# Performance work log

Measured on AMD Instinct MI355X. Metric: run time of the kernel, lower is better.

## Reference

```python
import jax, jax.numpy as jnp
from jax import lax

D_MODEL = 1024
BATCH = 8
SEQ = 2048
DEPTH = 2

GRID_W = 64
CTX_LEN = 256
Q_BLOCK = 128
ROPE_THETA = 10000.0
EPS = 1e-6

GQA_HEADS = 8
GQA_KV_HEADS = 2
GQA_GROUP = GQA_HEADS // GQA_KV_HEADS
GQA_HEAD_DIM = 64
GQA_SCALE = GQA_HEAD_DIM ** -0.5
MLA_HEADS = 8
MLA_Q_RANK = 384
MLA_KV_RANK = 256
MLA_NOPE_DIM = 64
MLA_ROPE_DIM = 32
MLA_V_DIM = 64
MLA_SCALE = (MLA_NOPE_DIM + MLA_ROPE_DIM) ** -0.5
MLA_UQ_WIDTH = MLA_HEADS * (MLA_NOPE_DIM + MLA_ROPE_DIM)
MLA_UKV_WIDTH = MLA_HEADS * (MLA_NOPE_DIM + MLA_V_DIM)
FOURIER_GROUPS = 4
FOURIER_GROUP_DIM = 128
FOURIER_WIDTH = FOURIER_GROUPS * FOURIER_GROUP_DIM
N_BRANCH = 3
FFN_HIDDEN = -(-8 * D_MODEL // (3 * 256)) * 256

IN_WIDTHS = (
    GQA_HEADS * GQA_HEAD_DIM,
    GQA_KV_HEADS * GQA_HEAD_DIM,
    GQA_KV_HEADS * GQA_HEAD_DIM,
    MLA_Q_RANK,
    MLA_KV_RANK,
    MLA_ROPE_DIM,
    FOURIER_WIDTH,
    N_BRANCH * D_MODEL,
)
IN_WIDTH = sum(IN_WIDTHS)


def rms_norm(x, g):
    xf = x.astype(jnp.float32)
    y = xf * lax.rsqrt(jnp.mean(xf * xf, axis=-1, keepdims=True) + EPS)
    return (y * g.astype(jnp.float32)).astype(x.dtype)


def modulate(x, g, shift, scale):
    return rms_norm(x, g) * (1 + scale) + shift


def split_in(p):
    idx, acc = [], 0
    for w in IN_WIDTHS[:-1]:
        acc += w
        idx.append(acc)
    return jnp.split(p, idx, axis=-1)


def axial_rope_tables(rows, dim):
    row_id = jnp.repeat(jnp.arange(rows), GRID_W)
    col_id = jnp.tile(jnp.arange(GRID_W), rows)
    half = dim // 2
    freqs = ROPE_THETA ** (-jnp.arange(0, half, 2, dtype=jnp.float32) / half)

    def axis_angles(pos):
        ang = pos.astype(jnp.float32)[:, None] * freqs[None, :]
        return jnp.concatenate([ang, ang], axis=-1)

    ang = jnp.concatenate([axis_angles(row_id), axis_angles(col_id)], axis=-1)
    return jnp.cos(ang), jnp.sin(ang)


def apply_rope(x, cos, sin):
    dim = x.shape[-1]
    q = dim // 4
    xr = x.reshape(*x.shape[:-1], 2, 2, q)
    rot = jnp.concatenate([-xr[..., 1:2, :], xr[..., 0:1, :]], axis=-2).reshape(x.shape)
    out = x.astype(jnp.float32) * cos[None, :, None, :] + rot.astype(jnp.float32) * sin[None, :, None, :]
    return out.astype(x.dtype)


def attend(q, k, v, scale):
    B, N = q.shape[:2]
    nb = N // Q_BLOCK
    qb = jnp.moveaxis(q.reshape(B, nb, Q_BLOCK, *q.shape[2:]), 1, 0)

    def one_block(qblk):
        s = jnp.einsum('bqkgd,bmkd->bkgqm', qblk, k, preferred_element_type=jnp.float32) * scale
        p = jax.nn.softmax(s, axis=-1).astype(v.dtype)
        return jnp.einsum('bkgqm,bmke->bqkge', p, v)

    o = lax.map(one_block, qb)
    o = jnp.moveaxis(o, 0, 1)
    return o.reshape(B, N, -1)


def gqa_queries(pq, g_q, rope):
    B, N, _ = pq.shape
    q = rms_norm(pq.reshape(B, N, GQA_HEADS, GQA_HEAD_DIM), g_q)
    if rope is not None:
        q = apply_rope(q, *rope)
    return q.reshape(B, N, GQA_KV_HEADS, GQA_GROUP, GQA_HEAD_DIM)


def gqa_keys_values(pk, pv, g_k, rope):
    B, N, _ = pk.shape
    k = rms_norm(pk.reshape(B, N, GQA_KV_HEADS, GQA_HEAD_DIM), g_k)
    if rope is not None:
        k = apply_rope(k, *rope)
    v = pv.reshape(B, N, GQA_KV_HEADS, GQA_HEAD_DIM)
    return k, v


def mla_queries(pcq, g_cq, w_uq, g_qn, g_qr, rope):
    B, N, _ = pcq.shape
    q = (rms_norm(pcq, g_cq) @ w_uq).reshape(B, N, MLA_HEADS, MLA_NOPE_DIM + MLA_ROPE_DIM)
    qn = rms_norm(q[..., :MLA_NOPE_DIM], g_qn)
    qr = rms_norm(q[..., MLA_NOPE_DIM:], g_qr)
    if rope is not None:
        qr = apply_rope(qr, *rope)
    return jnp.concatenate([qn, qr], axis=-1)[:, :, :, None, :]


def mla_keys_values(pckv, pkr, g_ckv, w_ukv, g_kn, g_kr, rope):
    B, N, _ = pckv.shape
    kv = (rms_norm(pckv, g_ckv) @ w_ukv).reshape(B, N, MLA_HEADS, MLA_NOPE_DIM + MLA_V_DIM)
    kn = rms_norm(kv[..., :MLA_NOPE_DIM], g_kn)
    v = kv[..., MLA_NOPE_DIM:]
    kr = rms_norm(pkr, g_kr)[:, :, None, :]
    if rope is not None:
        kr = apply_rope(kr, *rope)
    k = jnp.concatenate([kn, jnp.broadcast_to(kr, (B, N, MLA_HEADS, MLA_ROPE_DIM))], axis=-1)
    return k, v


def fourier_mix(pf):
    B, N, _ = pf.shape
    f = pf.astype(jnp.float32).reshape(B, N, FOURIER_GROUPS, FOURIER_GROUP_DIM)
    f = jnp.fft.fft2(f, axes=(1, 3), norm="ortho").real
    return f.reshape(B, N, FOURIER_WIDTH).astype(pf.dtype)


def merge_branches(ya, yb, yc, pg, b_gate, w_br_a, w_br_b, w_br_c, w_out):
    B, N, _ = pg.shape
    g = jax.nn.sigmoid((pg + b_gate).astype(jnp.float32)).astype(ya.dtype)
    g = g.reshape(B, N, N_BRANCH, D_MODEL)
    m = g[:, :, 0] * (ya @ w_br_a) + g[:, :, 1] * (yb @ w_br_b) + g[:, :, 2] * (yc @ w_br_c)
    return m @ w_out


def swiglu(h, w_in, w_out):
    gate, up = jnp.split(h @ w_in, 2, axis=-1)
    return (jax.nn.silu(gate) * up) @ w_out


def setup_inputs(seed: int = 0) -> dict:
    key = jax.random.key(seed)
    ks = jax.random.split(key, 32)
    L, D = DEPTH, D_MODEL
    f32 = jnp.float32

    def w(k, shape, fan_in, gain=1.0):
        return jax.random.normal(k, shape, f32) * (gain * fan_in ** -0.5)

    def gain(k, shape):
        return 1.0 + 0.1 * jax.random.normal(k, shape, f32)

    def bias(k, shape):
        return 0.01 * jax.random.normal(k, shape, f32)

    return {
        "x": jax.random.normal(ks[0], (BATCH, SEQ, D), f32),
        "c": jax.random.normal(ks[1], (BATCH, D), f32),
        "ctx": jax.random.normal(ks[2], (BATCH, CTX_LEN, D), f32),
        "c_ctx": jax.random.normal(ks[3], (D,), f32),
        "w_mod": w(ks[4], (L, D, 6 * D), D, 0.5),
        "b_mod": bias(ks[5], (L, 6 * D)),
        "g_norm1": gain(ks[6], (L, D)),
        "g_norm2": gain(ks[7], (L, D)),
        "w_in": w(ks[8], (L, D, IN_WIDTH), D),
        "g_q_gqa": gain(ks[9], (L, GQA_HEAD_DIM)),
        "g_k_gqa": gain(ks[10], (L, GQA_HEAD_DIM)),
        "g_cq": gain(ks[11], (L, MLA_Q_RANK)),
        "g_ckv": gain(ks[12], (L, MLA_KV_RANK)),
        "w_uq": w(ks[13], (L, MLA_Q_RANK, MLA_UQ_WIDTH), MLA_Q_RANK),
        "w_ukv": w(ks[14], (L, MLA_KV_RANK, MLA_UKV_WIDTH), MLA_KV_RANK),
        "g_q_nope": gain(ks[15], (L, MLA_NOPE_DIM)),
        "g_k_nope": gain(ks[16], (L, MLA_NOPE_DIM)),
        "g_q_rope": gain(ks[17], (L, MLA_ROPE_DIM)),
        "g_k_rope": gain(ks[18], (L, MLA_ROPE_DIM)),
        "b_gate": bias(ks[19], (L, N_BRANCH * D)),
        "w_br_a": w(ks[20], (L, GQA_HEADS * GQA_HEAD_DIM, D), GQA_HEADS * GQA_HEAD_DIM),
        "w_br_b": w(ks[21], (L, MLA_HEADS * MLA_V_DIM, D), MLA_HEADS * MLA_V_DIM),
        "w_br_c": w(ks[22], (L, FOURIER_WIDTH, D), FOURIER_WIDTH),
        "w_out": w(ks[23], (L, D, D), D),
        "w_ffn_in": w(ks[24], (L, D, 2 * FFN_HIDDEN), D),
        "w_ffn_out": w(ks[25], (L, FFN_HIDDEN, D), FFN_HIDDEN),
    }


def reference(x, c, ctx, c_ctx, w_mod, b_mod, g_norm1, g_norm2, w_in, g_q_gqa, g_k_gqa,
              g_cq, g_ckv, w_uq, w_ukv, g_q_nope, g_k_nope, g_q_rope, g_k_rope, b_gate,
              w_br_a, w_br_b, w_br_c, w_out, w_ffn_in, w_ffn_out):
    B, N, D = x.shape
    ROWS = N // GRID_W
    rope_a = axial_rope_tables(ROWS, GQA_HEAD_DIM)
    rope_b = axial_rope_tables(ROWS, MLA_ROPE_DIM)
    silu_c = jax.nn.silu(c)
    silu_cc = jax.nn.silu(c_ctx)
    xc = ctx

    for l in range(DEPTH):
        last = l == DEPTH - 1
        mod = (silu_c @ w_mod[l] + b_mod[l])[:, None, :]
        mod_c = (silu_cc @ w_mod[l] + b_mod[l])[None, None, :]
        sh1, sc1, gt1, sh2, sc2, gt2 = jnp.split(mod, 6, axis=-1)
        csh1, csc1, cgt1, csh2, csc2, cgt2 = jnp.split(mod_c, 6, axis=-1)

        h = modulate(x, g_norm1[l], sh1, sc1)
        hc = modulate(xc, g_norm1[l], csh1, csc1)
        p_q, p_k, p_v, p_cq, p_ckv, p_kr, p_f, p_g = split_in(h @ w_in[l])
        c_q, c_k, c_v, c_cq, c_ckv, c_kr, c_f, c_g = split_in(hc @ w_in[l])

        kc_a, vc_a = gqa_keys_values(c_k, c_v, g_k_gqa[l], None)
        kc_b, vc_b = mla_keys_values(c_ckv, c_kr, g_ckv[l], w_ukv[l], g_k_nope[l], g_k_rope[l], None)

        q_a = gqa_queries(p_q, g_q_gqa[l], rope_a)
        k_a, v_a = gqa_keys_values(p_k, p_v, g_k_gqa[l], rope_a)
        ya = attend(q_a, jnp.concatenate([kc_a, k_a], axis=1),
                    jnp.concatenate([vc_a, v_a], axis=1), GQA_SCALE)
        q_b = mla_queries(p_cq, g_cq[l], w_uq[l], g_q_nope[l], g_q_rope[l], rope_b)
        k_b, v_b = mla_keys_values(p_ckv, p_kr, g_ckv[l], w_ukv[l], g_k_nope[l], g_k_rope[l], rope_b)
        yb = attend(q_b, jnp.concatenate([kc_b, k_b], axis=1),
                    jnp.concatenate([vc_b, v_b], axis=1), MLA_SCALE)
        yc = fourier_mix(p_f)

        x_new = x + gt1 * merge_branches(ya, yb, yc, p_g, b_gate[l], w_br_a[l], w_br_b[l],
                                         w_br_c[l], w_out[l])
        x_new = x_new + gt2 * swiglu(modulate(x_new, g_norm2[l], sh2, sc2), w_ffn_in[l], w_ffn_out[l])

        if not last:
            qc_a = gqa_queries(c_q, g_q_gqa[l], None)
            yca = attend(qc_a, kc_a, vc_a, GQA_SCALE)
            qc_b = mla_queries(c_cq, g_cq[l], w_uq[l], g_q_nope[l], g_q_rope[l], None)
            ycb = attend(qc_b, kc_b, vc_b, MLA_SCALE)
            ycc = fourier_mix(c_f)
            xc = xc + cgt1 * merge_branches(yca, ycb, ycc, c_g, b_gate[l], w_br_a[l], w_br_b[l],
                                            w_br_c[l], w_out[l])
            xc = xc + cgt2 * swiglu(modulate(xc, g_norm2[l], csh2, csc2), w_ffn_in[l], w_ffn_out[l])

        x = x_new

    return x
```

## Files before the change

kernel.hip:

```cpp
#include <hip/hip_runtime.h>
#include <hip/hip_cooperative_groups.h>
#include <cstdint>
#include <cstdio>
namespace cg = cooperative_groups;

#ifndef MK_MULTI
#define MK_MULTI 0
#endif

#define LAS __attribute__((address_space(3)))
typedef unsigned short bf16;
typedef short bf16x8 __attribute__((ext_vector_type(8)));
typedef short s16x4 __attribute__((ext_vector_type(4)));
typedef float f32x2 __attribute__((ext_vector_type(2)));
typedef float f32x4 __attribute__((ext_vector_type(4)));
typedef float f32x16 __attribute__((ext_vector_type(16)));
typedef unsigned u32x2 __attribute__((ext_vector_type(2)));
typedef unsigned u32x4 __attribute__((ext_vector_type(4)));
typedef __bf16 bf16x2_t __attribute__((ext_vector_type(2)));

constexpr int DM = 1024, NB = 8, SEQ = 2048, CTX = 256, NKEY = CTX + SEQ;
constexpr int ML = NB * SEQ, MC = NB * CTX, MT = ML + MC;
constexpr int INW = 5024, NINP = 5120;
constexpr int FFH = 2816;
// ... 35 lines not shown
constexpr size_t O_KB = O_VA + (size_t)NB * NKEY * 128 * 2;
constexpr size_t O_VB = O_KB + (size_t)NB * NKEY * 768 * 2;
constexpr size_t O_ZT1 = O_VB + (size_t)NB * NKEY * 512 * 2;
constexpr size_t O_END = O_ZT1 + 32 * MiB;
static_assert(O_END <= 256 * MiB, "d_ws map exceeds 256 MiB");
static_assert(O_WOUT + 2 * MiB <= O_XC, "W region");
static_assert(O_WFO + (size_t)1024 * 2816 * 2 <= O_G, "ffn weights overlay");
static_assert(O_G + (size_t)MT * 3072 * 2 <= O_END, "gates overlay");
static_assert(O_DFTC + 64 * KiB <= O_W, "dft region");
static_assert(O_STATCKV + (size_t)MT * 4 * 4 <= O_DN, "stats region");

__device__ __forceinline__ unsigned cvtpk(float lo, float hi) { f32x2 v = {lo, hi}; bf16x2_t b = __builtin_convertvector(v, bf16x2_t); return __builtin_bit_cast(unsigned, b); }
__device__ __forceinline__ u32x2 pk4(f32x4 v) { u32x2 r; r.x = cvtpk(v[0], v[1]); r.y = cvtpk(v[2], v[3]); return r; }
__device__ __forceinline__ float bf2f(unsigned short h) { return __uint_as_float((unsigned)h << 16); }
__device__ __forceinline__ f32x4 unpk4(u32x2 w) { f32x4 r; r[0] = __uint_as_float(w.x << 16); r[1] = __uint_as_float(w.x & 0xffff0000u); r[2] = __uint_as_float(w.y << 16); r[3] = __uint_as_float(w.y & 0xffff0000u); return r; }
__device__ __forceinline__ float wave_sum(float v) {
#pragma unroll
    for (int o = 1; o < 64; o <<= 1) v += __shfl_xor(v, o);
    return v;
}
__device__ __forceinline__ float fq_sum(float v) { v += __shfl_xor(v, 16); v += __shfl_xor(v, 32); return v; }
__device__ __forceinline__ float sigmoidf_(float x) { return __builtin_amdgcn_rcpf(1.0f + __expf(-x)); }

namespace pg8 {
constexpr int BM = 256, BK = 64, HALF = 128, HTB = HALF * BK * 2, STAGE_BYTES = 8 * HTB, NXCD = 8, WGM = 8;
__host__ __device__ __forceinline__ int lds_byte(int r, int c) { const int st = (r >> 4) * 2 + (c >> 5), rr = r & 15, cc = c & 31, ob = rr * 64 + cc * 2; return st * 1024 + (ob ^ (((ob >> 9) & 1) << 5)); }
__host__ __device__ __forceinline__ void stage_rc(int b, int& R, int& C) { const int st = b / 1024, sb = b % 1024, swz = sb ^ (((sb >> 9) & 1) << 5); R = (st >> 1) * 16 + swz / 64; C = (st & 1) * 32 + (swz % 64) / 2; }

struct Unit { int pm, pn, kb; const char* A; const char* B; };
struct Gemm { int lda, ldb, K; };
// ... 204 lines not shown
#pragma unroll
                    for (int bj = 0; bj < 2; ++bj)
#pragma unroll
                        for (int n = 0; n < 2; ++n) *(u32x2*)(dst + 32 * bj + 16 * n + 4 * fq) = pk4(o[bj][n]);
                }
            (void)isv;
        } else if (pn == 3 || pn == 5) {
            bf16* dstb = (pn == 3) ? CQ : CKV; const int ld = (pn == 3) ? 384 : 256;
            float* st = (pn == 3) ? stat_cq : stat_ckv; const int sld = (pn == 3) ? 8 : 4;
#pragma unroll
            for (int ai = 0; ai < 2; ++ai)
#pragma unroll
                for (int m = 0; m < 4; ++m) {
                    const size_t row = (size_t)u.pm * 256 + 128 * ai + 64 * wr + 16 * m + fr; float ss = 0.f;
#pragma unroll
                    for (int bj = 0; bj < 2; ++bj)
#pragma unroll
                        for (int n = 0; n < 2; ++n) { const f32x4 x = acc[ai][bj][m][n]; ss += (x[0] * x[0] + x[1] * x[1]) + (x[2] * x[2] + x[3] * x[3]);
                            *(u32x2*)(dstb + row * ld + 128 * bj + 32 * wc + 16 * n + 4 * fq) = pk4(x); }
                    ss = fq_sum(ss);
                    if (fq == 0) st[row * sld + wc] = ss;
                }
        } else if (pn == 4) {
            f32x4 gk0[2]; (void)gk0;
#pragma unroll
            for (int ai = 0; ai < 2; ++ai)
#pragma unroll
                for (int m = 0; m < 4; ++m) {
                    const int rt = 128 * ai + 64 * wr + 16 * m + fr; const size_t row = (size_t)u.pm * 256 + rt; float ss = 0.f;
#pragma unroll
                    for (int n = 0; n < 2; ++n) { const f32x4 x = acc[ai][0][m][n]; ss += (x[0] * x[0] + x[1] * x[1]) + (x[2] * x[2] + x[3] * x[3]);
                        *(u32x2*)(CQ + row * 384 + 256 + 32 * wc + 16 * n + 4 * fq) = pk4(x); }
                    ss = fq_sum(ss);
                    if (fq == 0) stat_cq[row * 8 + 4 + wc] = ss;
                    if (wc == 0) {
                        const int row_id = (ri.tok0 + 128 * ai + 64 * wr) >> 6, col_id = 16 * m + fr;
                        f32x4 a[2], o[2]; a[0] = acc[ai][1][m][0]; a[1] = acc[ai][1][m][1];
                        rope32(a, gkr, 1.0f, rope, row_id, col_id, ropeB, fq, o);
                        const size_t key = (size_t)ri.b * NKEY + (ri.ctx ? rt : 256 + ri.tok0 + rt);
                        bf16* dst = KB + key * 768 + 64 + 16 * (fq >> 1) + 4 * (fq & 1);
                        const u32x2 w0 = pk4(o[0]), w1 = pk4(o[1]);
#pragma unroll
                        for (int h = 0; h < 8; ++h) { *(u32x2*)(dst + h * 96) = w0; *(u32x2*)(dst + h * 96 + 8) = w1; }
                    }
                }
        } else if (pn < 8) {
#pragma unroll
            for (int ai = 0; ai < 2; ++ai)
#pragma unroll
                for (int m = 0; m < 4; ++m) {
                    const size_t row = (size_t)u.pm * 256 + 128 * ai + 64 * wr + 16 * m + fr;
#pragma unroll
                    for (int bj = 0; bj < 2; ++bj)
#pragma unroll
                        for (int n = 0; n < 2; ++n) *(u32x2*)(PF + row * 512 + (pn - 6) * 256 + 128 * bj + 32 * wc + 16 * n + 4 * fq) = pk4(acc[ai][bj][m][n]);
                }
        } else {
            const int c0 = (pn - 8) * 256 + 32 * wc + 4 * fq;
            f32x4 bv[2][2];
#pragma unroll
            for (int bj = 0; bj < 2; ++bj)
#pragma unroll
                for (int n = 0; n < 2; ++n) bv[bj][n] = *(const f32x4*)(bgate + c0 + 128 * bj + 16 * n);
#pragma unroll
            for (int ai = 0; ai < 2; ++ai)
#pragma unroll
                for (int m = 0; m < 4; ++m) {
                    const size_t row = (size_t)u.pm * 256 + 128 * ai + 64 * wr + 16 * m + fr;
#pragma unroll
                    for (int bj = 0; bj < 2; ++bj)
#pragma unroll
                        for (int n = 0; n < 2; ++n) { f32x4 x = acc[ai][bj][m][n] + bv[bj][n];
                            x[0] = sigmoidf_(x[0]); x[1] = sigmoidf_(x[1]); x[2] = sigmoidf_(x[2]); x[3] = sigmoidf_(x[3]);
                            *(u32x2*)(G + row * 3072 + c0 + 128 * bj + 16 * n) = pk4(x); }
                }
        }
        return false;
    }
};

struct EpiUq {
    bf16 *QBN, *QBR; const float *stat_cq, *gqn, *gqr, *ropeB;
    __device__ __forceinline__ bool operator()(Acc& acc, const Unit& u, int wr, int wc, int fr_, int fq_) const {
        int fr = fr_, fq = fq_; asm volatile("" : "+v"(fr), "+v"(fq));
        const RowInfo ri = row_info(u.pm); const bool rope = !ri.ctx;
        f32x4 g[2][2];
#pragma unroll
        for (int bj = 0; bj < 2; ++bj)
#pragma unroll
// ... 94 lines not shown
        for (int ai = 0; ai < 2; ++ai)
#pragma unroll
            for (int m = 0; m < 4; ++m) {
                const int ch = gch * 128 + 64 * wr + 16 * m + fr;
                bf16* dst = ZT + ((size_t)b * 512 + ch) * (2 * NP) + ai * NP + u.pn * 256;
#pragma unroll
                for (int bj = 0; bj < 2; ++bj)
#pragma unroll
                    for (int n = 0; n < 2; ++n) *(u32x2*)(dst + 128 * bj + 32 * wc + 16 * n + 4 * fq) = pk4(acc[ai][bj][m][n]);
            }
        return false;
    }
};

struct EpiMerge {
    const bf16* G; bf16* MB;
    __device__ __forceinline__ bool operator()(Acc& acc, const Unit& u, int wr, int wc, int fr_, int fq_) const {
        int fr = fr_, fq = fq_; asm volatile("" : "+v"(fr), "+v"(fq));
        const int kb = u.kb; const int c0 = u.pn * 256 + 32 * wc + 4 * fq;
#pragma unroll
        for (int ai = 0; ai < 2; ++ai)
#pragma unroll
            for (int m = 0; m < 4; ++m) {
                const size_t row = (size_t)u.pm * 256 + 128 * ai + 64 * wr + 16 * m + fr;
                const bf16* gp = G + row * 3072 + c0;
#pragma unroll
                for (int bj = 0; bj < 2; ++bj)
#pragma unroll
                    for (int n = 0; n < 2; ++n) {
                        const int co = 128 * bj + 16 * n;
                        if (kb < 2) { const f32x4 ga = unpk4(*(const u32x2*)(gp + kb * 1024 + co)), gb = unpk4(*(const u32x2*)(gp + (kb + 1) * 1024 + co));
                            f32x4 r; r[0] = ga[0] / gb[0]; r[1] = ga[1] / gb[1]; r[2] = ga[2] / gb[2]; r[3] = ga[3] / gb[3]; acc[ai][bj][m][n] *= r; }
                        else { const f32x4 gc = unpk4(*(const u32x2*)(gp + 2048 + co)); *(u32x2*)(MB + row * 1024 + c0 + co) = pk4(acc[ai][bj][m][n] * gc); }
                    }
            }
        return kb < 2;
    }
};

struct EpiRes {
    const float *xin_lat, *xin_ctx; float *xout_lat, *xout_ctx; const float* gate;
    __device__ __forceinline__ bool operator()(Acc& acc, const Unit& u, int wr, int wc, int fr_, int fq_) const {
        int fr = fr_, fq = fq_; asm volatile("" : "+v"(fr), "+v"(fq));
        const RowInfo ri = row_info(u.pm); const int s = ri.ctx ? 8 : ri.b;
        const int c0 = u.pn * 256 + 32 * wc + 4 * fq;
        const float* xin = ri.ctx ? xin_ctx + (size_t)(u.pm - 64) * 256 * 1024 : xin_lat + (size_t)u.pm * 256 * 1024;
        float* xout = ri.ctx ? xout_ctx + (size_t)(u.pm - 64) * 256 * 1024 : xout_lat + (size_t)u.pm * 256 * 1024;
        f32x4 gv[2][2];
#pragma unroll
// ... 12 lines not shown
                asm volatile("" ::: "memory");
            }
        return false;
    }
};

struct EpiSwiglu {
    bf16* ACT;
    __device__ __forceinline__ bool operator()(Acc& acc, const Unit& u, int wr, int wc, int fr_, int fq_) const {
        int fr = fr_, fq = fq_; asm volatile("" : "+v"(fr), "+v"(fq));
#pragma unroll
        for (int ai = 0; ai < 2; ++ai)
#pragma unroll
            for (int m = 0; m < 4; ++m) {
                const size_t row = (size_t)u.pm * 256 + 128 * ai + 64 * wr + 16 * m + fr;
#pragma unroll
                for (int n = 0; n < 2; ++n) { const f32x4 gt = acc[ai][0][m][n], up = acc[ai][1][m][n]; f32x4 o;
                    o[0] = gt[0] * sigmoidf_(gt[0]) * up[0]; o[1] = gt[1] * sigmoidf_(gt[1]) * up[1]; o[2] = gt[2] * sigmoidf_(gt[2]) * up[2]; o[3] = gt[3] * sigmoidf_(gt[3]) * up[3];
                    *(u32x2*)(ACT + row * FFH + u.pn * 128 + 32 * wc + 16 * n + 4 * fq) = pk4(o); }
            }
        return false;
    }
};

namespace att {
constexpr int KSLOT = 12288, VSLOT = 8192;
constexpr int L_K = 0, L_V = 2 * KSLOT, L_WS = L_V + 2 * VSLOT, L_OST = L_WS + NWAVES * 64 * 4, L_BYTES = L_OST + NWAVES * 4096;
__device__ __forceinline__ int crow(int r, int hi) { return (r & 3) + 8 * (r >> 2) + 4 * hi; }
__device__ __forceinline__ float max3f(float a, float b, float c) { return __builtin_fmaxf(__builtin_fmaxf(a, b), c); }
__device__ __forceinline__ float rowmax(const f32x16& p0, const f32x16& p1) {
    float a = max3f(p0[0], p0[1], p1[0]), b = max3f(p0[2], p0[3], p1[1]); a = max3f(a, p1[2], p1[3]);
#pragma unroll
    for (int r = 4; r < 16; r += 4) { a = max3f(a, p0[r], p0[r + 1]); b = max3f(b, p0[r + 2], p0[r + 3]); a = max3f(a, p1[r], p1[r + 1]); b = max3f(b, p1[r + 2], p1[r + 3]); }
    const float m = __builtin_fmaxf(a, b);
// ... 337 lines not shown
    __syncthreads();
}
constexpr int LDS_MISC = 131072 + 1024;
constexpr size_t CTL_ZERO_BYTES = 64 * KiB;

struct Args { const float* in[26]; float* out; unsigned char* ws; int ph_lo, ph_hi; };
constexpr int LDS_BYTES = 147456;
constexpr int NPHASE = 21;

typedef const __attribute__((address_space(4))) unsigned char* KP;
__device__ __forceinline__ const float* kin(KP kp, int k) { return *(const float* const __attribute__((address_space(4)))*)(kp + 8 * k); }
__device__ __forceinline__ float* kout(KP kp) { return *(float* const __attribute__((address_space(4)))*)(kp + 208); }
__device__ __forceinline__ unsigned char* kws(KP kp) { return *(unsigned char* const __attribute__((address_space(4)))*)(kp + 216); }
static_assert(sizeof(Args) == 232, "Args layout");
struct Ctx {
    LAS unsigned char* lds; int tid, lane, wave, vcu, G; unsigned char* ws;
};

enum MatId { M_WIN = 0, M_WUQ, M_WUKV, M_NAT, M_FFI };
__device__ __forceinline__ int rope_perm(int p) { const int n = p >> 4, fq = (p >> 2) & 3, j = p & 3; return 16 * (fq >> 1) + 8 * n + 4 * (fq & 1) + j; }
__device__ __forceinline__ int head_perm(int pc, int& wc) { wc = (pc >> 5) & 3; return 32 * (pc >> 7) + (pc & 31); }
__device__ __forceinline__ int src_col(int mat, int n) {
    const int t = n >> 8, pc = n & 255; int wc;
    switch (mat) {
    case M_WIN:
        if (t < 2) { const int d = head_perm(pc, wc); return (4 * t + wc) * 64 + d; }
        if (t == 2) { const int d = head_perm(pc, wc); return wc < 2 ? 512 + wc * 64 + d : 640 + (wc - 2) * 64 + d; }
        if (t == 3) return 768 + pc;
        if (t == 4) { if (pc < 128) return 768 + 256 + pc; if (pc < 160) return 1408 + rope_perm(pc - 128); return -1; }
        if (t == 5) return 1152 + pc;
        if (t < 8) return 1440 + (t - 6) * 256 + pc;
        return 1952 + (t - 8) * 256 + pc;
    case M_WUQ:
        if (t < 2) { const int d = head_perm(pc, wc); return (4 * t + wc) * 96 + d; }
        { const int bj = pc >> 7, w2 = (pc >> 5) & 3; return (4 * bj + w2) * 96 + 64 + rope_perm(pc & 31); }
    case M_WUKV:
        { const int d = head_perm(pc, wc); return t < 2 ? (4 * t + wc) * 128 + d : (4 * (t - 2) + wc) * 128 + 64 + d; }
    case M_FFI:
        return pc < 128 ? t * 128 + pc : FFH + t * 128 + (pc - 128);
    default: return n;
    }
}
__device__ __forceinline__ void xpose_item(const float* W, int ldw, const float* kscale, bf16* WT, int ldo, int kcol0, int mat, int nblk, int item, LAS float* scr, int lane) {
    const int kb = item / nblk, nb = item % nblk, k0 = 64 * kb, n0 = 32 * nb;
    const int sc = src_col(mat, n0 + (lane & 31));
#pragma unroll 8
    for (int i = 0; i < 32; ++i) { const int kk = 2 * i + (lane >> 5); float v = 0.f; if (sc >= 0) { v = W[(size_t)(k0 + kk) * ldw + sc]; if (kscale) v *= kscale[k0 + kk]; } scr[kk * 33 + (lane & 31)] = v; }
    asm volatile("s_waitcnt lgkmcnt(0)" ::: "memory");
    const int c = lane & 7;
#pragma unroll
    for (int j = 0; j < 4; ++j) { const int n = (lane >> 3) + 8 * j; const LAS float* s = scr + (8 * c) * 33 + n;
        u32x4 o; o.x = cvtpk(s[0 * 33], s[1 * 33]); o.y = cvtpk(s[2 * 33], s[3 * 33]); o.z = cvtpk(s[4 * 33], s[5 * 33]); o.w = cvtpk(s[6 * 33], s[7 * 33]);
        *(u32x4*)(WT + (size_t)(n0 + n) * ldo + kcol0 + k0 + 8 * c) = o; }
    asm volatile("s_waitcnt lgkmcnt(0)" ::: "memory");
}
__device__ __forceinline__ void run_xjob(const Ctx& F, int& base, const float* W, int ldw, const float* kscale, bf16* WT, int ldo, int kcol0, int mat, int K, int N) {
    LAS float* scr = (LAS float*)(F.lds + F.wave * 16384);
    const int gw = F.vcu * NWAVES + F.wave, NGW = F.G * NWAVES;
    const int nblk = N / 32, nit = (K / 64) * nblk;
    int first = gw - (base % NGW); if (first < 0) first += NGW;
    for (int it = first; it < nit; it += NGW) xpose_item(W, ldw, kscale, WT, ldo, kcol0, mat, nblk, it, scr, F.lane);
    base += nit;
}

__device__ __forceinline__ void norm_pass(const Ctx& F, const float* x_lat, const float* x_ctx, bf16* HB, const float* gnorm, const float* mod_l, int shift_off, int nrows) {
    const int gw = F.vcu * NWAVES + F.wave, NGW = F.G * NWAVES;
    const int per = (nrows + NGW - 1) / NGW; const int r0 = gw * per, r1 = min(nrows, r0 + per);
    int cur_s = -1; f32x4 ca[4], cb[4];
    for (int r = r0; r < r1; ++r) {
        const bool ctx = r >= ML; const int s = ctx ? 8 : r >> 11;
        if (s != cur_s) { cur_s = s; const float* sh = mod_l + s * 6144 + shift_off; const float* scl = sh + 1024;
#pragma unroll
            for (int j = 0; j < 4; ++j) { const f32x4 g = *(const f32x4*)(gnorm + 256 * j + 4 * F.lane); const f32x4 sc1 = *(const f32x4*)(scl + 256 * j + 4 * F.lane); ca[j] = g * (sc1 + 1.0f); cb[j] = *(const f32x4*)(sh + 256 * j + 4 * F.lane); } }
// ... 44 lines not shown
      for (int i = gt; i < 2048 * 2048 / 2; i += NT_) { const int n = i >> 10, k = (i & 1023) * 2; float s0, c0, s1, c1;
          sincospif((float)((n * k) & 2047) * (1.0f / 1024.0f), &s0, &c0); sincospif((float)((n * (k + 1)) & 2047) * (1.0f / 1024.0f), &s1, &c1);
          *(unsigned*)(DN + (size_t)n * 4096 + k) = cvtpk(c0 * sc, c1 * sc); *(unsigned*)(DN + (size_t)n * 4096 + 2048 + k) = cvtpk(-s0 * sc, -s1 * sc); } }
    { const float sc = 0.0625f;
      for (int i = gt; i < 256 * 256; i += NT_) { const int n = i >> 8, k = i & 255; float s0, c0; sincospif((float)((n * k) & 255) * (1.0f / 128.0f), &s0, &c0);
          DN2[n * 512 + k] = (bf16)(cvtpk(c0 * sc, 0.f) & 0xffff); DN2[n * 512 + 256 + k] = (bf16)(cvtpk(-s0 * sc, 0.f) & 0xffff); } }
    { const float sc = 0.08838834764831845f;
      for (int i = gt; i < 256 * 128; i += NT_) { const int r = i >> 7, k = i & 127; float s0, c0; sincospif((float)(((r & 127) * k) & 127) * (1.0f / 64.0f), &s0, &c0);
          DC[i] = (bf16)(cvtpk((r < 128 ? c0 : s0) * sc, 0.f) & 0xffff); } }
}
__device__ __forceinline__ void convert_weights_main(const Ctx& F, KP kp, int l) {
    int base = 0;
    run_xjob(F, base, kin(kp, 8) + (size_t)l * 1024 * INW, INW, nullptr, (bf16*)(F.ws + O_WIN), 1024, 0, M_WIN, 1024, NINP);
    run_xjob(F, base, kin(kp, 13) + (size_t)l * 384 * 768, 768, kin(kp, 11) + l * 384, (bf16*)(F.ws + O_WUQ), 384, 0, M_WUQ, 384, 768);
    run_xjob(F, base, kin(kp, 14) + (size_t)l * 256 * 1024, 1024, kin(kp, 12) + l * 256, (bf16*)(F.ws + O_WUKV), 256, 0, M_WUKV, 256, 1024);
    run_xjob(F, base, kin(kp, 20) + (size_t)l * 512 * 1024, 1024, nullptr, (bf16*)(F.ws + O_WBR), 1536, 0, M_NAT, 512, 1024);
    run_xjob(F, base, kin(kp, 21) + (size_t)l * 512 * 1024, 1024, nullptr, (bf16*)(F.ws + O_WBR), 1536, 512, M_NAT, 512, 1024);
    run_xjob(F, base, kin(kp, 22) + (size_t)l * 512 * 1024, 1024, nullptr, (bf16*)(F.ws + O_WBR), 1536, 1024, M_NAT, 512, 1024);
    run_xjob(F, base, kin(kp, 23) + (size_t)l * 1024 * 1024, 1024, nullptr, (bf16*)(F.ws + O_WOUT), 1024, 0, M_NAT, 1024, 1024);
}
__device__ __forceinline__ void convert_weights_ffn(const Ctx& F, KP kp, int l) {
    int base = 0;
    run_xjob(F, base, kin(kp, 24) + (size_t)l * 1024 * 2 * FFH, 2 * FFH, nullptr, (bf16*)(F.ws + O_WFI), 1024, 0, M_FFI, 1024, 2 * FFH);
    run_xjob(F, base, kin(kp, 25) + (size_t)l * FFH * 1024, 1024, nullptr, (bf16*)(F.ws + O_WFO), FFH, 0, M_NAT, FFH, 1024);
}

struct F1Sched {
    int nb_tok, G, c, row0, rows_per_b, nunits; const char* A; const char* PF;
    __device__ __forceinline__ bool next(int i, Unit& u) const {
        const long L = (long)i * G + c; if (L >= nunits) return false;
        const int j = (int)L % nb_tok, bg = (int)L / nb_tok, gch = bg & 3, b = bg >> 2;
        u.pm = b * 4 + gch; u.pn = j; u.kb = 0; u.A = A; u.B = PF + ((size_t)(row0 + b * rows_per_b + j * 256) * 512 + gch * 128) * 2; return true;
    }
// ... 24 lines not shown
    extern __shared__ __attribute__((aligned(16))) unsigned char lds_raw[];
    const int c = (int)blockIdx.x, G = (int)gridDim.x;
#if !MK_MULTI
    cg::grid_group grid = cg::this_grid();
    if (threadIdx.x < 2) ((volatile LAS unsigned*)((LAS unsigned char*)lds_raw + LDS_MISC))[threadIdx.x] = 0u;
    __syncthreads();
    const XcdBarrier xbar = xcd_barrier_post((unsigned*)(*(unsigned char* const __attribute__((address_space(4)))*)((KP)__builtin_amdgcn_kernarg_segment_ptr() + 216) + O_CTL) + 1024, (volatile LAS unsigned*)((LAS unsigned char*)lds_raw + LDS_MISC));
#define GRID_SYNC(first) do { if (first) grid.sync(); else xcd_barrier(xbar); } while (0)
#else
#define GRID_SYNC(first) do {} while (0)
#endif
    for (int ph = args.ph_lo; ph < args.ph_hi; ++ph) {
        KP kp = (KP)__builtin_amdgcn_kernarg_segment_ptr(); asm volatile("" : "+s"(kp));
        int tid_ = threadIdx.x; asm volatile("" : "+v"(tid_));
        Ctx F; F.lds = (LAS unsigned char*)lds_raw; F.tid = tid_; F.lane = tid_ & 63; F.wave = __builtin_amdgcn_readfirstlane(tid_ >> 6);
        F.G = G; F.vcu = (G % 8 == 0) ? (c % 8) * (G / 8) + c / 8 : c;
        unsigned char* ws = kws(kp); F.ws = ws; float* const outp = kout(kp);
        const float* mod = (const float*)(ws + O_MOD);
        const float* ropeA = (const float*)(ws + O_ROPEA); const float* ropeB = (const float*)(ws + O_ROPEB);
        float* stat_cq = (float*)(ws + O_STATCQ); float* stat_ckv = (float*)(ws + O_STATCKV);
        bf16* HB = (bf16*)(ws + O_HB); bf16* PF = (bf16*)(ws + O_PF); bf16* QA = (bf16*)(ws + O_QA); bf16* QBN = (bf16*)(ws + O_QBN); bf16* QBR = (bf16*)(ws + O_QBR);
        bf16* CQ = (bf16*)(ws + O_CQ); bf16* CKV = (bf16*)(ws + O_CKV); bf16* KA = (bf16*)(ws + O_KA); bf16* VA = (bf16*)(ws + O_VA); bf16* KB = (bf16*)(ws + O_KB); bf16* VB = (bf16*)(ws + O_VB);
        bf16* GT = (bf16*)(ws + O_G); bf16* ACT = (bf16*)(ws + O_G); bf16* MB = HB; bf16* YC = PF;
        float* XC = (float*)(ws + O_XC);
        if (ph == 0) { if (SUB_ON(10))
            for (int rep_ = 0; rep_ < REP(1); ++rep_) { mod_items(F, kp); table_items(F); convert_weights_main(F, kp, 0); }
        } else {
            const int l = (ph - 1) / 10, sub = (ph - 1) % 10;
            const bool L1 = (l == 1);
            const int nMt = L1 ? 64 : 72;
            const float* xin_lat = L1 ? outp : kin(kp, 0); const float* xin_ctx = L1 ? XC : kin(kp, 2);
            const float* mod_l = mod + (size_t)l * 9 * 6144;
            bf16* ZT = L1 ? (bf16*)(ws + O_ZT1) : (bf16*)outp; bf16* ZTC = (bf16*)outp + (size_t)8 * 512 * 4096;
            switch (sub) {
            case 0: if (SUB_ON(0)) {
                if (L1) convert_weights_main(F, kp, 1);
                for (int rep_ = 0; rep_ < REP(2); ++rep_) norm_pass(F, xin_lat, xin_ctx, HB, kin(kp, 6) + l * 1024, mod_l, 0, MT);
            } break;
            case 1: if (SUB_ON(1)) {
                EpiIn E{QA, KA, VA, CQ, CKV, KB, PF, GT, stat_cq, stat_ckv, kin(kp, 9) + l * 64, kin(kp, 10) + l * 64, kin(kp, 18) + l * 32, kin(kp, 19) + l * 3072, ropeA, ropeB};
                const Gemm g{1024, 1024, 1024};
                RectSched S{L1 ? 64 : 72, 8, 0, G, c, 1, ~0ull, (const char*)HB, 0, 0, (const char*)(ws + O_WIN), (size_t)256 * 1024 * 2, (size_t)256 * 1024 * 2, 0};
                pg8::gemm_phase(F.lds, g, S, E);
                if (L1) { RectSched S2{8, 3, 64, G, c, 1, 0x542ull, (const char*)HB, 0, 0, (const char*)(ws + O_WIN), (size_t)256 * 1024 * 2, (size_t)256 * 1024 * 2, 0};
                    pg8::gemm_phase(F.lds, g, S2, E); }
            } break;
            case 2: if (SUB_ON(2)) {
                for (int rep_ = 0; rep_ < REP(4); ++rep_) { EpiUq E{QBN, QBR, stat_cq, kin(kp, 15) + l * 64, kin(kp, 17) + l * 32, ropeB}; const Gemm g{384, 384, 384};
                  RectSched S{L1 ? 64 : 72, 3, 0, G, c, 1, ~0ull, (const char*)CQ, 0, 0, (const char*)(ws + O_WUQ), (size_t)256 * 384 * 2, (size_t)256 * 384 * 2, 0};
                  pg8::gemm_phase(F.lds, g, S, E); }
                for (int rep_ = 0; rep_ < REP(8); ++rep_) { EpiUkv E{KB, VB, stat_ckv, kin(kp, 16) + l * 64}; const Gemm g{256, 256, 256};
// ... 40 lines not shown
                for (int rep_ = 0; rep_ < REP(128); ++rep_) { EpiStore E{YC, 512}; const Gemm g{4096, 4096, 4096};
                  F2Sched S{8, G, (c + 128) % G, 0, 2048, 128, (const char*)(ws + O_DN), (const char*)ZT, 4096};
                  pg8::gemm_phase(F.lds, g, S, E); }
                if (!L1) { EpiStore E{YC, 512}; const Gemm g{512, 512, 512};
                  F2Sched S{1, G, c, ML, 256, 16, (const char*)(ws + O_DN256), (const char*)ZTC, 512};
                  pg8::gemm_phase(F.lds, g, S, E); }
            } break;
            case 4: if (SUB_ON(4)) {
                EpiIn E{QA, KA, VA, CQ, CKV, KB, PF, GT, stat_cq, stat_ckv, kin(kp, 9) + l * 64, kin(kp, 10) + l * 64, kin(kp, 18) + l * 32, kin(kp, 19) + l * 3072, ropeA, ropeB};
                const Gemm g{1024, 1024, 1024};
                RectSched S{nMt, 12, 0, G, c, 1, ~0ull, (const char*)HB, 0, 0, (const char*)(ws + O_WIN) + (size_t)8 * 256 * 1024 * 2, (size_t)256 * 1024 * 2, (size_t)256 * 1024 * 2, 0};
                struct PnShift { RectSched s; __device__ __forceinline__ bool next(int i, Unit& u) const { if (!s.next(i, u)) return false; u.pn += 8; return true; } } S8{S};
                for (int rep_ = 0; rep_ < REP(256); ++rep_) pg8::gemm_phase(F.lds, g, S8, E);
            } break;
            case 5: if (SUB_ON(5)) {
                for (int rep_ = 0; rep_ < REP(512); ++rep_) { EpiMerge E{GT, MB}; const Gemm g{512, 1536, 512};
                RectSched S{nMt, 4, 0, G, c, 3, ~0ull, (const char*)QA, (size_t)((const char*)QBN - (const char*)QA), (size_t)((const char*)YC - (const char*)QA), (const char*)(ws + O_WBR), (size_t)256 * 512 * 2, (size_t)256 * 1536 * 2, (size_t)512 * 2};
                pg8::gemm_phase(F.lds, g, S, E); }
            } break;
            case 6: if (SUB_ON(6)) {
                EpiRes E{xin_lat, xin_ctx, outp, XC, mod_l + 2048}; const Gemm g{1024, 1024, 1024};
                RectSched S{nMt, 4, 0, G, c, 1, ~0ull, (const char*)MB, 0, 0, (const char*)(ws + O_WOUT), (size_t)256 * 1024 * 2, (size_t)256 * 1024 * 2, 0};
                pg8::gemm_phase(F.lds, g, S, E);
            } break;
            case 7: if (SUB_ON(7)) {
                for (int rep_ = 0; rep_ < REP(1024); ++rep_) convert_weights_ffn(F, kp, l);
                for (int rep_ = 0; rep_ < REP(2048); ++rep_) norm_pass(F, outp, XC, HB, kin(kp, 7) + l * 1024, mod_l, 3072, L1 ? ML : MT);
            } break;
            case 8: if (SUB_ON(8)) {
                for (int rep_ = 0; rep_ < REP(4096); ++rep_) { EpiSwiglu E{ACT}; const Gemm g{1024, 1024, 1024};
                RectSched S{nMt, 22, 0, G, c, 1, ~0ull, (const char*)HB, 0, 0, (const char*)(ws + O_WFI), (size_t)256 * 1024 * 2, (size_t)256 * 1024 * 2, 0};
                pg8::gemm_phase(F.lds, g, S, E); }
            } break;
            case 9: if (SUB_ON(9)) {
                EpiRes E{outp, XC, outp, XC, mod_l + 5120}; const Gemm g{FFH, FFH, FFH};
                RectSched S{nMt, 4, 0, G, c, 1, ~0ull, (const char*)ACT, 0, 0, (const char*)(ws + O_WFO), (size_t)256 * FFH * 2, (size_t)256 * FFH * 2, 0};
                pg8::gemm_phase(F.lds, g, S, E);
            } break;
            }
        }
        if (ph + 1 < args.ph_hi) { GRID_SYNC(ph == 0); }
    }
}

extern "C" void kernel_launch(void* const* d_in, const int* in_sizes, int n_in, void* d_out, int out_size, void* d_ws, size_t ws_size, hipStream_t stream) {
    static int grid = 0;
    if (grid == 0) {
        if (n_in != 26 || out_size != ML * DM || ws_size < O_END) { fprintf(stderr, "kernel_launch: unexpected shapes (n_in %d out %d ws %zu)\n", n_in, out_size, ws_size); grid = -1; return; }
        int dev = 0, cus = 0, per_cu = 0;
        hipGetDevice(&dev); hipDeviceGetAttribute(&cus, hipDeviceAttributeMultiprocessorCount, dev);
        if (hipFuncSetAttribute((const void*)fwd_kernel, hipFuncAttributeMaxDynamicSharedMemorySize, LDS_BYTES) != hipSuccess) { fprintf(stderr, "kernel_launch: hipFuncSetAttribute failed\n"); grid = -1; return; }
        hipOccupancyMaxActiveBlocksPerMultiprocessor(&per_cu, (const void*)fwd_kernel, NTHR, LDS_BYTES);
// ... 20 lines not shown
```

Measured before the change: 2.739 ms.

## Quantize branch gates to uint8, widen epilogue stores, overlap weight conversion

The three sigmoid gates per token are now stored as uint8 (scaled by 255, clamped to at least 1) instead of bf16, and the merge epilogue dequantizes them, using a reciprocal for the gate ratios. This halves gate traffic but makes the gates coarser. The weight columns of several projections are permuted (pg32) so each lane holds 8 contiguous outputs, letting the epilogues issue 128-bit packed bf16 stores instead of 64-bit ones. When the grid has 256 CUs, the FFN and next-layer weight conversions move into CUs 32 and up after the out-projection and FFN-out GEMMs, which use few tiles, so they no longer run as separate work in later phases.

```diff
diff --git a/kernel.hip b/kernel.hip
--- a/kernel.hip
+++ b/kernel.hip
@@ -73,6 +73,10 @@
 __device__ __forceinline__ u32x2 pk4(f32x4 v) { u32x2 r; r.x = cvtpk(v[0], v[1]); r.y = cvtpk(v[2], v[3]); return r; }
 __device__ __forceinline__ float bf2f(unsigned short h) { return __uint_as_float((unsigned)h << 16); }
 __device__ __forceinline__ f32x4 unpk4(u32x2 w) { f32x4 r; r[0] = __uint_as_float(w.x << 16); r[1] = __uint_as_float(w.x & 0xffff0000u); r[2] = __uint_as_float(w.y << 16); r[3] = __uint_as_float(w.y & 0xffff0000u); return r; }
+__device__ __forceinline__ u32x4 pk8(f32x4 a, f32x4 b) { u32x4 r; r.x = cvtpk(a[0], a[1]); r.y = cvtpk(a[2], a[3]); r.z = cvtpk(b[0], b[1]); r.w = cvtpk(b[2], b[3]); return r; }
+__device__ __forceinline__ unsigned q8(float g) { return (unsigned)__builtin_rintf(__builtin_fminf(__builtin_fmaxf(g * 255.0f, 1.0f), 255.0f)); }
+__device__ __forceinline__ unsigned q8x4(f32x4 g) { return q8(g[0]) | (q8(g[1]) << 8) | (q8(g[2]) << 16) | (q8(g[3]) << 24); }
+__device__ __forceinline__ f32x4 uq8x4(unsigned w) { f32x4 r; r[0] = (float)(w & 0xffu); r[1] = (float)((w >> 8) & 0xffu); r[2] = (float)((w >> 16) & 0xffu); r[3] = (float)(w >> 24); return r; }
 __device__ __forceinline__ float wave_sum(float v) {
 #pragma unroll
     for (int o = 1; o < 64; o <<= 1) v += __shfl_xor(v, o);
@@ -307,10 +311,9 @@
                 for (int m = 0; m < 4; ++m) {
                     const size_t row = (size_t)u.pm * 256 + 128 * ai + 64 * wr + 16 * m + fr; float ss = 0.f;
 #pragma unroll
-                    for (int bj = 0; bj < 2; ++bj)
-#pragma unroll
-                        for (int n = 0; n < 2; ++n) { const f32x4 x = acc[ai][bj][m][n]; ss += (x[0] * x[0] + x[1] * x[1]) + (x[2] * x[2] + x[3] * x[3]);
-                            *(u32x2*)(dstb + row * ld + 128 * bj + 32 * wc + 16 * n + 4 * fq) = pk4(x); }
+                    for (int bj = 0; bj < 2; ++bj) { const f32x4 x = acc[ai][bj][m][0], y = acc[ai][bj][m][1];
+                        ss += (x[0] * x[0] + x[1] * x[1]) + (x[2] * x[2] + x[3] * x[3]) + (y[0] * y[0] + y[1] * y[1]) + (y[2] * y[2] + y[3] * y[3]);
+                        *(u32x4*)(dstb + row * ld + 128 * bj + 32 * wc + 8 * fq) = pk8(x, y); }
                     ss = fq_sum(ss);
                     if (fq == 0) st[row * sld + wc] = ss;
                 }
@@ -321,9 +324,9 @@
 #pragma unroll
                 for (int m = 0; m < 4; ++m) {
                     const int rt = 128 * ai + 64 * wr + 16 * m + fr; const size_t row = (size_t)u.pm * 256 + rt; float ss = 0.f;
-#pragma unroll
-                    for (int n = 0; n < 2; ++n) { const f32x4 x = acc[ai][0][m][n]; ss += (x[0] * x[0] + x[1] * x[1]) + (x[2] * x[2] + x[3] * x[3]);
-                        *(u32x2*)(CQ + row * 384 + 256 + 32 * wc + 16 * n + 4 * fq) = pk4(x); }
+                    { const f32x4 x = acc[ai][0][m][0], y = acc[ai][0][m][1];
+                      ss += (x[0] * x[0] + x[1] * x[1]) + (x[2] * x[2] + x[3] * x[3]) + (y[0] * y[0] + y[1] * y[1]) + (y[2] * y[2] + y[3] * y[3]);
+                      *(u32x4*)(CQ + row * 384 + 256 + 32 * wc + 8 * fq) = pk8(x, y); }
                     ss = fq_sum(ss);
                     if (fq == 0) stat_cq[row * 8 + 4 + wc] = ss;
                     if (wc == 0) {
@@ -344,28 +347,28 @@
                 for (int m = 0; m < 4; ++m) {
                     const size_t row = (size_t)u.pm * 256 + 128 * ai + 64 * wr + 16 * m + fr;
 #pragma unroll
-                    for (int bj = 0; bj < 2; ++bj)
-#pragma unroll
-                        for (int n = 0; n < 2; ++n) *(u32x2*)(PF + row * 512 + (pn - 6) * 256 + 128 * bj + 32 * wc + 16 * n + 4 * fq) = pk4(acc[ai][bj][m][n]);
+                    for (int bj = 0; bj < 2; ++bj) *(u32x4*)(PF + row * 512 + (pn - 6) * 256 + 128 * bj + 32 * wc + 8 * fq) = pk8(acc[ai][bj][m][0], acc[ai][bj][m][1]);
                 }
         } else {
-            const int c0 = (pn - 8) * 256 + 32 * wc + 4 * fq;
+            const int c0 = (pn - 8) * 256 + 32 * wc + 8 * fq;
             f32x4 bv[2][2];
 #pragma unroll
             for (int bj = 0; bj < 2; ++bj)
 #pragma unroll
-                for (int n = 0; n < 2; ++n) bv[bj][n] = *(const f32x4*)(bgate + c0 + 128 * bj + 16 * n);
+                for (int n = 0; n < 2; ++n) bv[bj][n] = *(const f32x4*)(bgate + c0 + 128 * bj + 4 * n);
+            unsigned char* G8 = (unsigned char*)G;
 #pragma unroll
             for (int ai = 0; ai < 2; ++ai)
 #pragma unroll
                 for (int m = 0; m < 4; ++m) {
                     const size_t row = (size_t)u.pm * 256 + 128 * ai + 64 * wr + 16 * m + fr;
 #pragma unroll
-                    for (int bj = 0; bj < 2; ++bj)
+                    for (int bj = 0; bj < 2; ++bj) { u32x2 w;
 #pragma unroll
                         for (int n = 0; n < 2; ++n) { f32x4 x = acc[ai][bj][m][n] + bv[bj][n];
                             x[0] = sigmoidf_(x[0]); x[1] = sigmoidf_(x[1]); x[2] = sigmoidf_(x[2]); x[3] = sigmoidf_(x[3]);
-                            *(u32x2*)(G + row * 3072 + c0 + 128 * bj + 16 * n) = pk4(x); }
+                            if (n == 0) w.x = q8x4(x); else w.y = q8x4(x); }
+                        *(u32x2*)(G8 + row * 3072 + c0 + 128 * bj) = w; }
                 }
         }
         return false;
@@ -490,25 +493,26 @@
 };
 
 struct EpiMerge {
-    const bf16* G; bf16* MB;
+    const unsigned char* G8; bf16* MB;
     __device__ __forceinline__ bool operator()(Acc& acc, const Unit& u, int wr, int wc, int fr_, int fq_) const {
         int fr = fr_, fq = fq_; asm volatile("" : "+v"(fr), "+v"(fq));
-        const int kb = u.kb; const int c0 = u.pn * 256 + 32 * wc + 4 * fq;
+        const int kb = u.kb; const int c0 = u.pn * 256 + 32 * wc + 8 * fq;
 #pragma unroll
         for (int ai = 0; ai < 2; ++ai)
 #pragma unroll
             for (int m = 0; m < 4; ++m) {
                 const size_t row = (size_t)u.pm * 256 + 128 * ai + 64 * wr + 16 * m + fr;
-                const bf16* gp = G + row * 3072 + c0;
-#pragma unroll
-                for (int bj = 0; bj < 2; ++bj)
-#pragma unroll
-                    for (int n = 0; n < 2; ++n) {
-                        const int co = 128 * bj + 16 * n;
-                        if (kb < 2) { const f32x4 ga = unpk4(*(const u32x2*)(gp + kb * 1024 + co)), gb = unpk4(*(const u32x2*)(gp + (kb + 1) * 1024 + co));
-                            f32x4 r; r[0] = ga[0] / gb[0]; r[1] = ga[1] / gb[1]; r[2] = ga[2] / gb[2]; r[3] = ga[3] / gb[3]; acc[ai][bj][m][n] *= r; }
-                        else { const f32x4 gc = unpk4(*(const u32x2*)(gp + 2048 + co)); *(u32x2*)(MB + row * 1024 + c0 + co) = pk4(acc[ai][bj][m][n] * gc); }
-                    }
+                const unsigned char* gp = G8 + row * 3072 + c0;
+#pragma unroll
+                for (int bj = 0; bj < 2; ++bj) {
+                    if (kb < 2) { const u32x2 wa = *(const u32x2*)(gp + kb * 1024 + 128 * bj), wb = *(const u32x2*)(gp + (kb + 1) * 1024 + 128 * bj);
+#pragma unroll
+                        for (int n = 0; n < 2; ++n) { const f32x4 ga = uq8x4(n ? wa.y : wa.x), gb = uq8x4(n ? wb.y : wb.x);
+                            f32x4 r; r[0] = ga[0] * __builtin_amdgcn_rcpf(gb[0]); r[1] = ga[1] * __builtin_amdgcn_rcpf(gb[1]); r[2] = ga[2] * __builtin_amdgcn_rcpf(gb[2]); r[3] = ga[3] * __builtin_amdgcn_rcpf(gb[3]); acc[ai][bj][m][n] *= r; } }
+                    else { const u32x2 wc2 = *(const u32x2*)(gp + 2048 + 128 * bj);
+                        const f32x4 g0 = uq8x4(wc2.x) * (1.0f / 255.0f), g1 = uq8x4(wc2.y) * (1.0f / 255.0f);
+                        *(u32x4*)(MB + row * 1024 + c0 + 128 * bj) = pk8(acc[ai][bj][m][0] * g0, acc[ai][bj][m][1] * g1); }
+                }
             }
         return kb < 2;
     }
@@ -551,10 +555,11 @@
 #pragma unroll
             for (int m = 0; m < 4; ++m) {
                 const size_t row = (size_t)u.pm * 256 + 128 * ai + 64 * wr + 16 * m + fr;
-#pragma unroll
-                for (int n = 0; n < 2; ++n) { const f32x4 gt = acc[ai][0][m][n], up = acc[ai][1][m][n]; f32x4 o;
-                    o[0] = gt[0] * sigmoidf_(gt[0]) * up[0]; o[1] = gt[1] * sigmoidf_(gt[1]) * up[1]; o[2] = gt[2] * sigmoidf_(gt[2]) * up[2]; o[3] = gt[3] * sigmoidf_(gt[3]) * up[3];
-                    *(u32x2*)(ACT + row * FFH + u.pn * 128 + 32 * wc + 16 * n + 4 * fq) = pk4(o); }
+                f32x4 o[2];
+#pragma unroll
+                for (int n = 0; n < 2; ++n) { const f32x4 gt = acc[ai][0][m][n], up = acc[ai][1][m][n];
+                    o[n][0] = gt[0] * sigmoidf_(gt[0]) * up[0]; o[n][1] = gt[1] * sigmoidf_(gt[1]) * up[1]; o[n][2] = gt[2] * sigmoidf_(gt[2]) * up[2]; o[n][3] = gt[3] * sigmoidf_(gt[3]) * up[3]; }
+                *(u32x4*)(ACT + row * FFH + u.pn * 128 + 32 * wc + 8 * fq) = pk8(o[0], o[1]);
             }
         return false;
     }
@@ -922,30 +927,32 @@
 __device__ __forceinline__ unsigned char* kws(KP kp) { return *(unsigned char* const __attribute__((address_space(4)))*)(kp + 216); }
 static_assert(sizeof(Args) == 232, "Args layout");
 struct Ctx {
-    LAS unsigned char* lds; int tid, lane, wave, vcu, G; unsigned char* ws;
+    LAS unsigned char* lds; int tid, lane, wave, vcu, G; unsigned char* ws; int cv_rank, cv_n;
 };
 
-enum MatId { M_WIN = 0, M_WUQ, M_WUKV, M_NAT, M_FFI };
+enum MatId { M_WIN = 0, M_WUQ, M_WUKV, M_NAT, M_FFI, M_NATP };
 __device__ __forceinline__ int rope_perm(int p) { const int n = p >> 4, fq = (p >> 2) & 3, j = p & 3; return 16 * (fq >> 1) + 8 * n + 4 * (fq & 1) + j; }
 __device__ __forceinline__ int head_perm(int pc, int& wc) { wc = (pc >> 5) & 3; return 32 * (pc >> 7) + (pc & 31); }
+__device__ __forceinline__ int pg32(int x) { const int p = x & 31; return (x & ~31) | (8 * ((p >> 2) & 3) + 4 * (p >> 4) + (p & 3)); }
 __device__ __forceinline__ int src_col(int mat, int n) {
     const int t = n >> 8, pc = n & 255; int wc;
     switch (mat) {
     case M_WIN:
         if (t < 2) { const int d = head_perm(pc, wc); return (4 * t + wc) * 64 + d; }
         if (t == 2) { const int d = head_perm(pc, wc); return wc < 2 ? 512 + wc * 64 + d : 640 + (wc - 2) * 64 + d; }
-        if (t == 3) return 768 + pc;
-        if (t == 4) { if (pc < 128) return 768 + 256 + pc; if (pc < 160) return 1408 + rope_perm(pc - 128); return -1; }
-        if (t == 5) return 1152 + pc;
-        if (t < 8) return 1440 + (t - 6) * 256 + pc;
-        return 1952 + (t - 8) * 256 + pc;
+        if (t == 3) return 768 + pg32(pc);
+        if (t == 4) { if (pc < 128) return 768 + 256 + pg32(pc); if (pc < 160) return 1408 + rope_perm(pc - 128); return -1; }
+        if (t == 5) return 1152 + pg32(pc);
+        if (t < 8) return 1440 + (t - 6) * 256 + pg32(pc);
+        return 1952 + (t - 8) * 256 + pg32(pc);
     case M_WUQ:
         if (t < 2) { const int d = head_perm(pc, wc); return (4 * t + wc) * 96 + d; }
         { const int bj = pc >> 7, w2 = (pc >> 5) & 3; return (4 * bj + w2) * 96 + 64 + rope_perm(pc & 31); }
     case M_WUKV:
         { const int d = head_perm(pc, wc); return t < 2 ? (4 * t + wc) * 128 + d : (4 * (t - 2) + wc) * 128 + 64 + d; }
     case M_FFI:
-        return pc < 128 ? t * 128 + pc : FFH + t * 128 + (pc - 128);
+        return pc < 128 ? t * 128 + pg32(pc) : FFH + t * 128 + pg32(pc - 128);
+    case M_NATP: return pg32(n);
     default: return n;
     }
 }
@@ -964,7 +971,7 @@
 }
 __device__ __forceinline__ void run_xjob(const Ctx& F, int& base, const float* W, int ldw, const float* kscale, bf16* WT, int ldo, int kcol0, int mat, int K, int N) {
     LAS float* scr = (LAS float*)(F.lds + F.wave * 16384);
-    const int gw = F.vcu * NWAVES + F.wave, NGW = F.G * NWAVES;
+    const int gw = F.cv_rank * NWAVES + F.wave, NGW = F.cv_n * NWAVES;
     const int nblk = N / 32, nit = (K / 64) * nblk;
     int first = gw - (base % NGW); if (first < 0) first += NGW;
     for (int it = first; it < nit; it += NGW) xpose_item(W, ldw, kscale, WT, ldo, kcol0, mat, nblk, it, scr, F.lane);
@@ -1039,9 +1046,9 @@
     run_xjob(F, base, kin(kp, 8) + (size_t)l * 1024 * INW, INW, nullptr, (bf16*)(F.ws + O_WIN), 1024, 0, M_WIN, 1024, NINP);
     run_xjob(F, base, kin(kp, 13) + (size_t)l * 384 * 768, 768, kin(kp, 11) + l * 384, (bf16*)(F.ws + O_WUQ), 384, 0, M_WUQ, 384, 768);
     run_xjob(F, base, kin(kp, 14) + (size_t)l * 256 * 1024, 1024, kin(kp, 12) + l * 256, (bf16*)(F.ws + O_WUKV), 256, 0, M_WUKV, 256, 1024);
-    run_xjob(F, base, kin(kp, 20) + (size_t)l * 512 * 1024, 1024, nullptr, (bf16*)(F.ws + O_WBR), 1536, 0, M_NAT, 512, 1024);
-    run_xjob(F, base, kin(kp, 21) + (size_t)l * 512 * 1024, 1024, nullptr, (bf16*)(F.ws + O_WBR), 1536, 512, M_NAT, 512, 1024);
-    run_xjob(F, base, kin(kp, 22) + (size_t)l * 512 * 1024, 1024, nullptr, (bf16*)(F.ws + O_WBR), 1536, 1024, M_NAT, 512, 1024);
+    run_xjob(F, base, kin(kp, 20) + (size_t)l * 512 * 1024, 1024, nullptr, (bf16*)(F.ws + O_WBR), 1536, 0, M_NATP, 512, 1024);
+    run_xjob(F, base, kin(kp, 21) + (size_t)l * 512 * 1024, 1024, nullptr, (bf16*)(F.ws + O_WBR), 1536, 512, M_NATP, 512, 1024);
+    run_xjob(F, base, kin(kp, 22) + (size_t)l * 512 * 1024, 1024, nullptr, (bf16*)(F.ws + O_WBR), 1536, 1024, M_NATP, 512, 1024);
     run_xjob(F, base, kin(kp, 23) + (size_t)l * 1024 * 1024, 1024, nullptr, (bf16*)(F.ws + O_WOUT), 1024, 0, M_NAT, 1024, 1024);
 }
 __device__ __forceinline__ void convert_weights_ffn(const Ctx& F, KP kp, int l) {
@@ -1096,7 +1103,7 @@
         KP kp = (KP)__builtin_amdgcn_kernarg_segment_ptr(); asm volatile("" : "+s"(kp));
         int tid_ = threadIdx.x; asm volatile("" : "+v"(tid_));
         Ctx F; F.lds = (LAS unsigned char*)lds_raw; F.tid = tid_; F.lane = tid_ & 63; F.wave = __builtin_amdgcn_readfirstlane(tid_ >> 6);
-        F.G = G; F.vcu = (G % 8 == 0) ? (c % 8) * (G / 8) + c / 8 : c;
+        F.G = G; F.vcu = (G % 8 == 0) ? (c % 8) * (G / 8) + c / 8 : c; F.cv_rank = F.vcu; F.cv_n = G;
         unsigned char* ws = kws(kp); F.ws = ws; float* const outp = kout(kp);
         const float* mod = (const float*)(ws + O_MOD);
         const float* ropeA = (const float*)(ws + O_ROPEA); const float* ropeB = (const float*)(ws + O_ROPEB);
@@ -1116,7 +1123,7 @@
             bf16* ZT = L1 ? (bf16*)(ws + O_ZT1) : (bf16*)outp; bf16* ZTC = (bf16*)outp + (size_t)8 * 512 * 4096;
             switch (sub) {
             case 0: if (SUB_ON(0)) {
-                if (L1) convert_weights_main(F, kp, 1);
+                if (L1 && G != 256) convert_weights_main(F, kp, 1);
                 for (int rep_ = 0; rep_ < REP(2); ++rep_) norm_pass(F, xin_lat, xin_ctx, HB, kin(kp, 6) + l * 1024, mod_l, 0, MT);
             } break;
             case 1: if (SUB_ON(1)) {
@@ -1187,7 +1194,7 @@
                 for (int rep_ = 0; rep_ < REP(256); ++rep_) pg8::gemm_phase(F.lds, g, S8, E);
             } break;
             case 5: if (SUB_ON(5)) {
-                for (int rep_ = 0; rep_ < REP(512); ++rep_) { EpiMerge E{GT, MB}; const Gemm g{512, 1536, 512};
+                for (int rep_ = 0; rep_ < REP(512); ++rep_) { EpiMerge E{(const unsigned char*)GT, MB}; const Gemm g{512, 1536, 512};
                 RectSched S{nMt, 4, 0, G, c, 3, ~0ull, (const char*)QA, (size_t)((const char*)QBN - (const char*)QA), (size_t)((const char*)YC - (const char*)QA), (const char*)(ws + O_WBR), (size_t)256 * 512 * 2, (size_t)256 * 1536 * 2, (size_t)512 * 2};
                 pg8::gemm_phase(F.lds, g, S, E); }
             } break;
@@ -1195,9 +1202,10 @@
                 EpiRes E{xin_lat, xin_ctx, outp, XC, mod_l + 2048}; const Gemm g{1024, 1024, 1024};
                 RectSched S{nMt, 4, 0, G, c, 1, ~0ull, (const char*)MB, 0, 0, (const char*)(ws + O_WOUT), (size_t)256 * 1024 * 2, (size_t)256 * 1024 * 2, 0};
                 pg8::gemm_phase(F.lds, g, S, E);
+                if (!L1 && G == 256 && c >= 32) { F.cv_rank = c - 32; F.cv_n = 224; convert_weights_ffn(F, kp, 0); }
             } break;
             case 7: if (SUB_ON(7)) {
-                for (int rep_ = 0; rep_ < REP(1024); ++rep_) convert_weights_ffn(F, kp, l);
+                if (L1 || G != 256) for (int rep_ = 0; rep_ < REP(1024); ++rep_) convert_weights_ffn(F, kp, l);
                 for (int rep_ = 0; rep_ < REP(2048); ++rep_) norm_pass(F, outp, XC, HB, kin(kp, 7) + l * 1024, mod_l, 3072, L1 ? ML : MT);
             } break;
             case 8: if (SUB_ON(8)) {
@@ -1209,6 +1217,7 @@
                 EpiRes E{outp, XC, outp, XC, mod_l + 5120}; const Gemm g{FFH, FFH, FFH};
                 RectSched S{nMt, 4, 0, G, c, 1, ~0ull, (const char*)ACT, 0, 0, (const char*)(ws + O_WFO), (size_t)256 * FFH * 2, (size_t)256 * FFH * 2, 0};
                 pg8::gemm_phase(F.lds, g, S, E);
+                if (!L1 && G == 256 && c >= 32) { F.cv_rank = c - 32; F.cv_n = 224; convert_weights_main(F, kp, 1); }
             } break;
             }
         }
```

New measurement: 2.546 ms. -7.1%, faster.
